# Kernel tuning notes

Hardware: AMD Instinct MI355X
Metric: run time of the kernel (lower is better)

The kernel has to match this reference:

```python
import math
import jax, jax.numpy as jnp
from jax import lax

D_MODEL = 1024
BATCH = 4
SEQ = 4096
DEPTH = 2

GRID_W = 64
CTX_LEN = 256
N_MIXERS = 2
N_ATTN_LAYERS = (DEPTH + 1) // 2
N_SSM_LAYERS = DEPTH // 2
EPS = 1e-6

HEAD_DIM = 64
N_HEADS = D_MODEL // HEAD_DIM
N_KV_HEADS = N_HEADS // 4
Q_PER_KV = N_HEADS // N_KV_HEADS
Q_DIM = N_HEADS * HEAD_DIM
QKV_DIM = (N_HEADS + 2 * N_KV_HEADS) * HEAD_DIM
WINDOW = 128
BLOCK = 128
ROPE_FREQS = HEAD_DIM // 4
ROPE_BASE = 10000.0

D_INNER = 2 * D_MODEL
SSM_HEAD_DIM = 64
SSM_HEADS = D_INNER // SSM_HEAD_DIM
SSM_GROUPS = 8
HEADS_PER_GROUP = SSM_HEADS // SSM_GROUPS
D_STATE = 128
D_CONV = 3
CHUNK = 128
CONV_DIM = D_INNER + 2 * SSM_GROUPS * D_STATE
IN_PROJ_DIM = D_INNER + CONV_DIM + 2 * SSM_HEADS

D_FF = ((8 * D_MODEL // 3 + 255) // 256) * 256


F32 = jnp.float32


def rmsnorm(x, g):
    x32 = x.astype(F32)
    y = x32 * lax.rsqrt(jnp.mean(x32 * x32, axis=-1, keepdims=True) + EPS)
    return (y * g.astype(F32)).astype(x.dtype)


def modulate(x, g, shift, scale):
    return rmsnorm(x, g) * (1 + scale) + shift


def swiglu(h, w_gate, w_up, w_down):
    return (jax.nn.silu(h @ w_gate) * (h @ w_up)) @ w_down


def axial_rope_tables(L):
    rows = L // GRID_W
    row = jnp.repeat(jnp.arange(rows, dtype=F32), GRID_W)
    col = jnp.tile(jnp.arange(GRID_W, dtype=F32), rows)
    inv = ROPE_BASE ** (-jnp.arange(ROPE_FREQS, dtype=F32) / ROPE_FREQS)
    ang = jnp.stack([row, col], axis=-1)[:, :, None] * inv
    return jnp.cos(ang), jnp.sin(ang)


def axial_rope(x, cos, sin):
    xs = x.reshape(x.shape[:-1] + (2, 2, ROPE_FREQS))
    x1, x2 = xs[..., 0, :], xs[..., 1, :]
    c, s = cos[None, :, None], sin[None, :, None]
    out = jnp.stack([x1 * c - x2 * s, x2 * c + x1 * s], axis=-2)
    return out.reshape(x.shape).astype(x.dtype)


def softmax_with_sink(logits, sink):
    full = jnp.concatenate([logits, jnp.broadcast_to(sink, logits.shape[:-1] + (1,))], axis=-1)
    return jax.nn.softmax(full, axis=-1)[..., :-1]


def attention_mixer(h, hc, w_qkv, w_o, sinks, cos, sin, with_ctx_out):
    b, L, _ = h.shape
    C = hc.shape[1]
    q, k, v = jnp.split(h @ w_qkv, [Q_DIM, Q_DIM + N_KV_HEADS * HEAD_DIM], axis=-1)
    q = axial_rope(q.reshape(b, L, N_HEADS, HEAD_DIM), cos, sin)
    k = axial_rope(k.reshape(b, L, N_KV_HEADS, HEAD_DIM), cos, sin)
    v = v.reshape(b, L, N_KV_HEADS, HEAD_DIM)
    q = q.reshape(b, L, N_KV_HEADS, Q_PER_KV, HEAD_DIM)
    kc, vc = jnp.split(hc @ w_qkv[:, Q_DIM:], 2, axis=-1)
    kc = kc.reshape(b, C, N_KV_HEADS, HEAD_DIM)
    vc = vc.reshape(b, C, N_KV_HEADS, HEAD_DIM)
    sink = sinks.astype(F32).reshape(1, N_KV_HEADS, Q_PER_KV, 1, 1)
    scale = HEAD_DIM ** -0.5
    pad = ((0, 0), (BLOCK, BLOCK), (0, 0), (0, 0))
    kp, vp = jnp.pad(k, pad), jnp.pad(v, pad)
    offs_q = jnp.arange(BLOCK)
    offs_k = jnp.arange(3 * BLOCK) - BLOCK

    def block(n):
        start = n * BLOCK
        qb = lax.dynamic_slice_in_dim(q, start, BLOCK, axis=1)
        kb = lax.dynamic_slice_in_dim(kp, start, 3 * BLOCK, axis=1)
        vb = lax.dynamic_slice_in_dim(vp, start, 3 * BLOCK, axis=1)
        q_pos = start + offs_q
        k_pos = start + offs_k
        valid = ((jnp.abs(k_pos[None, :] - q_pos[:, None]) <= WINDOW)
                 & (k_pos >= 0)[None, :] & (k_pos < L)[None, :])
        s_ctx = jnp.einsum('bqgrd,bkgd->bgrqk', qb, kc).astype(F32) * scale
        s_win = jnp.einsum('bqgrd,bkgd->bgrqk', qb, kb).astype(F32) * scale
        s_win = jnp.where(valid, s_win, -jnp.inf)
        p = softmax_with_sink(jnp.concatenate([s_ctx, s_win], axis=-1), sink).astype(v.dtype)
        return (jnp.einsum('bgrqk,bkgd->bqgrd', p[..., :C], vc)
                + jnp.einsum('bgrqk,bkgd->bqgrd', p[..., C:], vb))

    o = lax.map(block, jnp.arange(L // BLOCK))
    o = jnp.moveaxis(o, 0, 1).reshape(b, L, Q_DIM)
    y = o @ w_o
    if not with_ctx_out:
        return y, None
    qc = (hc @ w_qkv[:, :Q_DIM]).reshape(b, C, N_KV_HEADS, Q_PER_KV, HEAD_DIM)
    sc = jnp.einsum('bqgrd,bkgd->bgrqk', qc, kc).astype(F32) * scale
    pc = softmax_with_sink(sc, sink).astype(vc.dtype)
    oc = jnp.einsum('bgrqk,bkgd->bqgrd', pc, vc).reshape(b, C, Q_DIM)
    return y, oc @ w_o


def centred_depthwise_conv(u, w, bias):
    K = w.shape[0]
    out = lax.conv_general_dilated(u, w[:, None, :], window_strides=(1,),
                                   padding=[(K // 2, K // 2)],
                                   dimension_numbers=('NWC', 'WIO', 'NWC'),
                                   feature_group_count=u.shape[-1])
    return out + bias


def ssm_project(u, w_in, conv_w, conv_b, dt_bias):
    b, L, _ = u.shape
    z, xbc, dt = jnp.split(u @ w_in, [D_INNER, D_INNER + CONV_DIM], axis=-1)
    xbc = jax.nn.silu(centred_depthwise_conv(xbc, conv_w, conv_b))
    xs, Bm, Cm = jnp.split(xbc, [D_INNER, D_INNER + SSM_GROUPS * D_STATE], axis=-1)
    dt = jax.nn.softplus(dt.reshape(b, L, 2, SSM_HEADS).astype(F32) + dt_bias.astype(F32))
    return (z,
            xs.reshape(b, L, SSM_GROUPS, HEADS_PER_GROUP, SSM_HEAD_DIM),
            Bm.reshape(b, L, SSM_GROUPS, D_STATE),
            Cm.reshape(b, L, SSM_GROUPS, D_STATE),
            dt.reshape(b, L, 2, SSM_GROUPS, HEADS_PER_GROUP))


def ssd_chunked(xs, dt, A, Bm, Cm, h0):
    b, L, G, HG, P = xs.shape
    nc = L // CHUNK
    x = xs.astype(F32).reshape(b, nc, CHUNK, G, HG, P)
    dt = dt.reshape(b, nc, CHUNK, G, HG)
    Bc = Bm.astype(F32).reshape(b, nc, CHUNK, G, D_STATE)
    Cc = Cm.astype(F32).reshape(b, nc, CHUNK, G, D_STATE)
    cum = jnp.cumsum(jnp.moveaxis(dt * A, 2, -1), axis=-1)
    xdt = x * dt[..., None]
    tri = jnp.tril(jnp.ones((CHUNK, CHUNK), dtype=bool))
    decay = jnp.exp(jnp.where(tri, cum[..., :, None] - cum[..., None, :], -jnp.inf))
    cb = jnp.einsum('bcign,bcjgn->bcgij', Cc, Bc)
    y_diag = jnp.einsum('bcghij,bcjghp->bcighp', cb[:, :, :, None] * decay, xdt)
    to_end = jnp.exp(cum[..., -1:] - cum)
    states = jnp.einsum('bcghj,bcjgn,bcjghp->bcghpn', to_end, Bc, xdt)
    chunk_decay = jnp.exp(cum[..., -1])

    def step(hs, inp):
        s, d = inp
        return d[..., None, None] * hs + s, hs

    h_final, h_start = lax.scan(step, h0.astype(F32),
                                (jnp.moveaxis(states, 1, 0), jnp.moveaxis(chunk_decay, 1, 0)))
    h_start = jnp.moveaxis(h_start, 0, 1)
    y_off = jnp.einsum('bcign,bcghpn,bcghi->bcighp', Cc, h_start, jnp.exp(cum))
    return (y_diag + y_off).reshape(b, L, G, HG, P).astype(xs.dtype), h_final


def ssd_final_state(xs, dt, A, Bm):
    cum = jnp.cumsum(dt * A, axis=1)
    decay = jnp.exp(cum[:, -1:] - cum)
    return jnp.einsum('blgh,blgn,blghp->bghpn', decay * dt, Bm.astype(F32), xs.astype(F32))


def bidirectional_ssd(xs, dt, A, Bm, Cm, h0_fwd, h0_bwd):
    flip = lambda u: jnp.flip(u, axis=1)
    y_f, h_f = ssd_chunked(xs, dt[:, :, 0], A[0], Bm, Cm, h0_fwd)
    y_b, h_b = ssd_chunked(flip(xs), flip(dt[:, :, 1]), A[1], flip(Bm), flip(Cm), h0_bwd)
    return y_f + flip(y_b), h_f, h_b


def ssm_output(y, xs, z, D_skip, norm_g, w_out):
    b, L = y.shape[:2]
    y = y + D_skip.reshape(SSM_GROUPS, HEADS_PER_GROUP)[:, :, None] * xs
    y = y.reshape(b, L, SSM_GROUPS, D_INNER // SSM_GROUPS) * jax.nn.silu(z).reshape(b, L, SSM_GROUPS, -1)
    y = rmsnorm(y, norm_g.reshape(SSM_GROUPS, -1))
    return y.reshape(b, L, D_INNER) @ w_out


def ssm_mixer(h, hc, w_in, conv_w, conv_b, dt_bias, A_log, D_skip, norm_g, w_out, with_ctx_out):
    A = -jnp.exp(A_log.astype(F32)).reshape(2, SSM_GROUPS, HEADS_PER_GROUP)
    zc, xc, Bc, Cc, dtc = ssm_project(hc, w_in, conv_w, conv_b, dt_bias)
    if with_ctx_out:
        zeros = jnp.zeros((hc.shape[0], SSM_GROUPS, HEADS_PER_GROUP, SSM_HEAD_DIM, D_STATE), F32)
        yc, hc_f, hc_b = bidirectional_ssd(xc, dtc, A, Bc, Cc, zeros, zeros)
        out_c = ssm_output(yc, xc, zc, D_skip, norm_g, w_out)
    else:
        hc_f = ssd_final_state(xc, dtc[:, :, 0], A[0], Bc)
        hc_b = ssd_final_state(jnp.flip(xc, 1), jnp.flip(dtc[:, :, 1], 1), A[1], jnp.flip(Bc, 1))
        out_c = None
    z, xs, Bm, Cm, dt = ssm_project(h, w_in, conv_w, conv_b, dt_bias)
    y, _, _ = bidirectional_ssd(xs, dt, A, Bm, Cm, hc_f, hc_b)
    return ssm_output(y, xs, z, D_skip, norm_g, w_out), out_c


def setup_inputs(seed: int = 0) -> dict:
    key = jax.random.key(seed)
    ks = jax.random.split(key, 24)
    nrm = lambda k, shape, s: jax.random.normal(k, shape, F32) * s
    dt_init = jnp.exp(jax.random.uniform(ks[16], (N_SSM_LAYERS, 2, SSM_HEADS), F32,
                                         minval=math.log(1e-3), maxval=math.log(1e-1)))
    return {
        "x": nrm(ks[0], (BATCH, SEQ, D_MODEL), 1.0),
        "c": nrm(ks[1], (BATCH, D_MODEL), 1.0),
        "ctx": nrm(ks[2], (BATCH, CTX_LEN, D_MODEL), 1.0),
        "c_ctx": nrm(ks[3], (D_MODEL,), 1.0),
        "ada_w": nrm(ks[4], (DEPTH, D_MODEL, 6 * D_MODEL), 0.5 * D_MODEL ** -0.5),
        "ada_b": nrm(ks[5], (DEPTH, 6 * D_MODEL), 0.01),
        "norm_mix_g": 1.0 + nrm(ks[6], (DEPTH, D_MODEL), 0.05),
        "norm_ffn_g": 1.0 + nrm(ks[7], (DEPTH, D_MODEL), 0.05),
        "attn_w_qkv": nrm(ks[8], (N_ATTN_LAYERS, D_MODEL, QKV_DIM), D_MODEL ** -0.5),
        "attn_w_o": nrm(ks[9], (N_ATTN_LAYERS, Q_DIM, D_MODEL), Q_DIM ** -0.5),
        "attn_sinks": nrm(ks[10], (N_ATTN_LAYERS, N_HEADS), 1.0),
        "ssm_w_in": nrm(ks[11], (N_SSM_LAYERS, D_MODEL, IN_PROJ_DIM), D_MODEL ** -0.5),
        "ssm_conv_w": nrm(ks[12], (N_SSM_LAYERS, D_CONV, CONV_DIM), D_CONV ** -0.5),
        "ssm_conv_b": nrm(ks[13], (N_SSM_LAYERS, CONV_DIM), 0.01),
        "ssm_dt_bias": dt_init + jnp.log(-jnp.expm1(-dt_init)),
        "ssm_A_log": jnp.log(jax.random.uniform(ks[14], (N_SSM_LAYERS, 2, SSM_HEADS), F32, minval=1.0, maxval=16.0)),
        "ssm_D": 1.0 + nrm(ks[15], (N_SSM_LAYERS, SSM_HEADS), 0.1),
        "ssm_norm_g": 1.0 + nrm(ks[17], (N_SSM_LAYERS, D_INNER), 0.05),
        "ssm_w_out": nrm(ks[18], (N_SSM_LAYERS, D_INNER, D_MODEL), D_INNER ** -0.5),
        "ffn_w_gate": nrm(ks[19], (DEPTH, D_MODEL, D_FF), D_MODEL ** -0.5),
        "ffn_w_up": nrm(ks[20], (DEPTH, D_MODEL, D_FF), D_MODEL ** -0.5),
        "ffn_w_down": nrm(ks[21], (DEPTH, D_FF, D_MODEL), D_FF ** -0.5),
        "final_norm_g": 1.0 + nrm(ks[22], (D_MODEL,), 0.05),
# ... rest of the reference not shown
```

## Files before the change

### kernel.hip

```cpp
#include <hip/hip_runtime.h>
#include <hip/hip_cooperative_groups.h>
#include <cstdio>
#include <cstdint>
namespace cg = cooperative_groups;
namespace pg8 {
#define PG8_LAS __attribute__((address_space(3)))
typedef unsigned short bf16_t;
typedef short bf16x8 __attribute__((ext_vector_type(8)));
typedef float f32x4 __attribute__((ext_vector_type(4)));
typedef unsigned u32x4 __attribute__((ext_vector_type(4)));
constexpr int BM = 256, BK = 64, HALF = 128, HTB = HALF * BK * 2  , STAGE_BYTES = 8 * HTB, NXCD = 8, WGM = 8;

__host__ __device__ __forceinline__ int lds_byte(int r, int c) { const int st = (r >> 4) * 2 + (c >> 5), rr = r & 15, cc = c & 31, ob = rr * 64 + cc * 2; return st * 1024 + (ob ^ (((ob >> 9) & 1) << 5)); }
__host__ __device__ __forceinline__ void stage_rc(int b, int& R, int& C) { const int st = b / 1024, sb = b % 1024, swz = sb ^ (((sb >> 9) & 1) << 5); R = (st >> 1) * 16 + swz / 64; C = (st & 1) * 32 + (swz % 64) / 2; }
__host__ __device__ __forceinline__ int perm32(int rho) { const int n = rho >> 4, i = rho & 15; return 8 * (i >> 2) + 4 * n + (i & 3); }

struct Unit { int pm, pn, pk; };
struct Gemm { const bf16_t* A; const bf16_t* Bt; int M, N, K, ld; };

struct StaticOrder {
    int nM, nN, nwg, G, c;
    __host__ __device__ void init(int M, int N, int G_, int c_) { nM = M / BM; nN = N / BM; nwg = nM * nN; G = G_; c = c_; }
    __host__ __device__ bool next(int i, Unit& u) const {
        const long L = (long)i * G + c; if (L >= nwg) return false;
// ... 645 lines not shown
}
DI void conv_apply(const ConvHalo& hh, bf16_t* X, const float* conv_w, const float* conv_b, int gw, int NGW, int lane) {
#pragma unroll
    for (int k = 0; k < CV_MAXK; ++k) {
        const int item = gw + k * NGW;
        if (item < CV_ITEMS) {
            const int r0 = (item >> 3) * CV_SEG, ch = (item & 7) * 512 + lane * 8;
            bf16_t* xp = X + (size_t)r0 * NXBC + ch;
            u32x4 rows[CV_SEG + 2]; rows[0] = hh.top[k]; rows[CV_SEG + 1] = hh.bot[k];
#pragma unroll
            for (int t = 0; t < CV_SEG; ++t) rows[t + 1] = *(const u32x4*)(xp + (size_t)t * NXBC);
            CW8 c;
            *(f32x4*)&c.w0[0] = *(const f32x4*)(conv_w + ch); *(f32x4*)&c.w0[4] = *(const f32x4*)(conv_w + ch + 4);
            *(f32x4*)&c.w1[0] = *(const f32x4*)(conv_w + 4096 + ch); *(f32x4*)&c.w1[4] = *(const f32x4*)(conv_w + 4096 + ch + 4);
            *(f32x4*)&c.w2[0] = *(const f32x4*)(conv_w + 8192 + ch); *(f32x4*)&c.w2[4] = *(const f32x4*)(conv_w + 8192 + ch + 4);
            *(f32x4*)&c.bs[0] = *(const f32x4*)(conv_b + ch); *(f32x4*)&c.bs[4] = *(const f32x4*)(conv_b + ch + 4);
#pragma unroll
            for (int t = 0; t < CV_SEG; ++t) { float o[8]; conv8(rows[t], rows[t + 1], rows[t + 2], c, o);
                u32x4 pk; pk.x = cvt_pk_bf16(o[0], o[1]); pk.y = cvt_pk_bf16(o[2], o[3]); pk.z = cvt_pk_bf16(o[4], o[5]); pk.w = cvt_pk_bf16(o[6], o[7]);
                *(u32x4*)(xp + (size_t)t * NXBC) = pk; }
        }
    }
}
DI void ssd_chunk(int b, int dir, int st, int& row0, int& seq_lo, int& seq_hi, bool& lat) {
    if (st < 2) { const int c = dir ? 1 - st : st; seq_lo = ML + b * 256; seq_hi = seq_lo + 256; row0 = seq_lo + 128 * c; lat = false; }
    else { const int ck = dir ? 33 - st : st - 2; seq_lo = b * SEQ; seq_hi = seq_lo + SEQ; row0 = seq_lo + 128 * ck; lat = true; }
}
DI u32x4 ld_row(const bf16_t* XBC, int grow, int seq_lo, int seq_hi, int ch) {
    u32x4 v = (u32x4){0u, 0u, 0u, 0u}; if (grow >= seq_lo && grow < seq_hi) v = *(const u32x4*)(XBC + (size_t)grow * NXBC + ch); return v;
}
DI void ssd_scan(LAS float* AR, int w, int lane, int dir, float d0, float d1, float A) {
    const int t0 = 2 * lane; const float a0 = d0 * A, a1 = d1 * A, s2 = a0 + a1; float incl = s2;
#pragma unroll
    for (int o = 1; o < 64; o <<= 1) { const float v = __shfl_up(incl, o); if (lane >= o) incl += v; }
    const float tot = __shfl(incl, 63);
    if (w == 0) {
        const float c0 = incl - s2 + a0, c1 = incl;
        const float cr = __shfl(c1, (lane & ~7) | 7);
        *(LAS f32x2*)(AR + t0) = (f32x2){c0, c1}; *(LAS f32x2*)(AR + 256 + t0) = (f32x2){d0, d1};
        *(LAS f32x2*)(AR + 768 + t0) = (f32x2){__expf(cr - c0) * d0, __expf(cr - c1) * d1};
        if (dir == 0) { *(LAS f32x2*)(AR + 512 + t0) = (f32x2){__expf(tot - c0) * d0, __expf(tot - c1) * d1}; *(LAS f32x2*)(AR + 640 + t0) = (f32x2){__expf(c0), __expf(c1)}; if (lane == 0) AR[1024] = __expf(tot); }
    } else {
        const float c0 = tot - (incl - s2), c1 = c0 - a0;
        const float cr = __shfl(c0, lane & ~7);
        *(LAS f32x2*)(AR + 128 + t0) = (f32x2){c0, c1}; *(LAS f32x2*)(AR + 384 + t0) = (f32x2){d0, d1};
        *(LAS f32x2*)(AR + 896 + t0) = (f32x2){__expf(cr - c0) * d0, __expf(cr - c1) * d1};
        if (dir == 1) { *(LAS f32x2*)(AR + 512 + t0) = (f32x2){__expf(tot - c0) * d0, __expf(tot - c1) * d1}; *(LAS f32x2*)(AR + 640 + t0) = (f32x2){__expf(c0), __expf(c1)}; if (lane == 0) AR[1024] = __expf(tot); }
    }
}
DI void ssd_phase(LAS unsigned char* lds, const bf16_t* XBC, const float* DT, bf16_t* Y, const float* conv_w, const float* conv_b, const float* A_log, const float* Dsk, int vcu, int G) {
    const int tid = threadIdx.x, lane = tid & 63, w = __builtin_amdgcn_readfirstlane(tid >> 6), fr = lane & 15, fq = lane >> 4, qq = (lane & 15) >> 2, pp = lane & 3;
    const int chgrp = tid & 15, rb = tid >> 4, chg = tid & 3, tx = tid >> 2;
    for (int u = vcu; u < 256; u += G) {
        const int b = u >> 6, g = (u >> 3) & 7, hd = g * 4 + ((u >> 1) & 3), ph = u & 1;
        const float Af = -__expf(A_log[hd]), Ab = -__expf(A_log[32 + hd]), Dv = Dsk[hd];
        const int xch = hd * 64 + ph * 32;
        const int chB = 2048 + g * 128 + chgrp * 8, chC = chB + 1024, chX = xch + chg * 8;
        __syncthreads();
        for (int dir = 0; dir < 2; ++dir) {
            f32x4 H[2]; H[0] = (f32x4){0.f, 0.f, 0.f, 0.f}; H[1] = H[0];
            const float Aw = w == 0 ? Af : Ab; const int dcol = (w == 0 ? 0 : 32) + hd;
            int row0, seq_lo, seq_hi; bool lat;
            ssd_chunk(b, dir, 0, row0, seq_lo, seq_hi, lat);
            u32x4 vB[4], vC[4], vX; u32x2 yold[2]; yold[0] = (u32x2){0u, 0u}; yold[1] = yold[0];
            u32x2 ypend[2]; ypend[0] = yold[0]; ypend[1] = yold[0]; bf16_t* ypp = nullptr;
#pragma unroll
            for (int q = 0; q < 4; ++q) { vB[q] = *(const u32x4*)(XBC + (size_t)(row0 + 4 * rb + q) * NXBC + chB); vC[q] = *(const u32x4*)(XBC + (size_t)(row0 + 4 * rb + q) * NXBC + chC); }
            vX = *(const u32x4*)(XBC + (size_t)(row0 + tx) * NXBC + chX);
            __syncthreads();
            if (w < 2) { const float* dp = DT + (size_t)(row0 + 2 * lane) * 64 + dcol; ssd_scan((LAS float*)(lds + S_AR), w, lane, dir, dp[0], dp[64], Aw); }
            for (int st = 0; st < 34; ++st) {
                LAS float* AR = (LAS float*)(lds + S_AR + (st & 1) * AR_BYTES);
                LAS float* CF = AR; LAS float* CBK = AR + 128; LAS float* DTF = AR + 256; LAS float* DTB = AR + 384; LAS float* WST = AR + 512; LAS float* ECUM = AR + 640;
                const bool need_diag = lat && dir == 0; const bool curlat = lat; const int currow0 = row0;
                __syncthreads();
#pragma unroll
                for (int pt = 0; pt < 2; ++pt)
#pragma unroll
                    for (int jj = 0; jj < 4; ++jj) *(LAS bf16_t*)(lds + S_HB + (16 * pt + 4 * fq + jj) * 272 + (16 * w + fr) * 2) = (bf16_t)(cvt_pk_bf16(H[pt][jj], 0.f) & 0xffffu);
                const float ws_ = WST[tx];
#pragma unroll
                for (int q = 0; q < 4; ++q) { *(LAS u32x4*)(lds + S_BM + (4 * rb + q) * 272 + chgrp * 16) = vB[q]; *(LAS u32x4*)(lds + S_CM + (4 * rb + q) * 272 + chgrp * 16) = vC[q]; }
                { *(LAS u32x4*)(lds + S_XS + tx * 80 + chg * 16) = vX;
                    u32x4 pk; pk.x = cvt_pk_bf16(bflo(vX.x) * ws_, bfhi(vX.x) * ws_); pk.y = cvt_pk_bf16(bflo(vX.y) * ws_, bfhi(vX.y) * ws_);
                    pk.z = cvt_pk_bf16(bflo(vX.z) * ws_, bfhi(vX.z) * ws_); pk.w = cvt_pk_bf16(bflo(vX.w) * ws_, bfhi(vX.w) * ws_);
                    *(LAS u32x4*)(lds + S_XW + tx * 80 + chg * 16) = pk; }
                __syncthreads();
                const int il = 16 * w + fr;
                const u32x2 ycur0 = yold[0], ycur1 = yold[1];
                float dn0 = 0.f, dn1 = 0.f;
                if (ypp) { *(u32x2*)ypp = ypend[0]; *(u32x2*)(ypp + 16) = ypend[1]; ypp = nullptr; }
                if (st + 1 < 34) {
                    ssd_chunk(b, dir, st + 1, row0, seq_lo, seq_hi, lat);
#pragma unroll
                    for (int q = 0; q < 4; ++q) { vB[q] = *(const u32x4*)(XBC + (size_t)(row0 + 4 * rb + q) * NXBC + chB); vC[q] = *(const u32x4*)(XBC + (size_t)(row0 + 4 * rb + q) * NXBC + chC); }
                    vX = *(const u32x4*)(XBC + (size_t)(row0 + tx) * NXBC + chX);
                    if (w < 2) { const float* dp = DT + (size_t)(row0 + 2 * lane) * 64 + dcol; dn0 = dp[0]; dn1 = dp[64]; }
                    if (dir == 1 && lat) { const bf16_t* yp = Y + (size_t)(row0 + il) * DIN + xch + 4 * fq; yold[0] = *(const u32x2*)yp; yold[1] = *(const u32x2*)(yp + 16); }
                }
                bf16x8 cfr[4];
#pragma unroll
                for (int ks = 0; ks < 4; ++ks) cfr[ks] = *(const LAS bf16x8*)(lds + S_CM + il * 272 + (32 * ks + 8 * fq) * 2);
                f32x4 yacc[2]; yacc[0] = (f32x4){0.f, 0.f, 0.f, 0.f}; yacc[1] = yacc[0];
                if (need_diag) {
                    const float cfi = CF[il], cbi = CBK[il];
                    bf16x8 mfr[4];
                    f32x4 ga[8];
#pragma unroll
                    for (int jt = 0; jt < 8; ++jt) ga[jt] = (f32x4){0.f, 0.f, 0.f, 0.f};
#pragma unroll
                    for (int ks = 0; ks < 4; ++ks) {
                        bf16x8 bfr[8];
#pragma unroll
                        for (int jt = 0; jt < 8; ++jt) bfr[jt] = *(const LAS bf16x8*)(lds + S_BM + (16 * jt + fr) * 272 + (32 * ks + 8 * fq) * 2);
#pragma unroll
                        for (int jt = 0; jt < 8; ++jt) ga[jt] = MFMA16(bfr[jt], cfr[ks], ga[jt]);
                    }
                    LAS float* E2F = AR + 768; LAS float* E2B = AR + 896;
#pragma unroll
                    for (int uu = 0; uu < 4; ++uu) {
                        float val[8];
#pragma unroll
                        for (int hf = 0; hf < 2; ++hf) {
                            const int jt = 2 * uu + hf;
                            const int j0 = 16 * jt + 4 * fq;
                            if (jt < w) {
                                const float e1 = __expf(cfi - CF[16 * jt + 15]); const f32x4 e2 = *(const LAS f32x4*)(E2F + j0);
#pragma unroll
                                for (int jj = 0; jj < 4; ++jj) val[hf * 4 + jj] = ga[jt][jj] * (e1 * e2[jj]);
                            } else if (jt > w) {
                                const float e1 = __expf(cbi - CBK[16 * jt]); const f32x4 e2 = *(const LAS f32x4*)(E2B + j0);
#pragma unroll
                                for (int jj = 0; jj < 4; ++jj) val[hf * 4 + jj] = ga[jt][jj] * (e1 * e2[jj]);
                            } else {
                                const f32x4 cfj = *(const LAS f32x4*)(CF + j0), cbj = *(const LAS f32x4*)(CBK + j0), dfj = *(const LAS f32x4*)(DTF + j0), dbj = *(const LAS f32x4*)(DTB + j0);
#pragma unroll
                                for (int jj = 0; jj < 4; ++jj) { const int j = j0 + jj;
                                    const float mf = (j <= il) ? __expf(fminf(cfi - cfj[jj], 0.f)) * dfj[jj] : 0.f;
                                    const float mb = (j >= il) ? __expf(fminf(cbi - cbj[jj], 0.f)) * dbj[jj] : 0.f;
                                    val[hf * 4 + jj] = ga[jt][jj] * (mf + mb); }
                            }
                        }
                        mfr[uu] = pack8(val[0], val[1], val[2], val[3], val[4], val[5], val[6], val[7]);
                    }
                    bf16x8 xfr[2][4];
#pragma unroll
                    for (int pt = 0; pt < 2; ++pt)
#pragma unroll
                        for (int uu = 0; uu < 4; ++uu) {
                            const s16x4 lo = tr4(lds + S_XS + (32 * uu + 4 * fq + qq) * 80 + pt * 32 + pp * 8), hi = tr4(lds + S_XS + (32 * uu + 16 + 4 * fq + qq) * 80 + pt * 32 + pp * 8);
                            xfr[pt][uu] = __builtin_shufflevector(lo, hi, 0, 1, 2, 3, 4, 5, 6, 7);
                        }
#pragma unroll
                    for (int uu = 0; uu < 4; ++uu)
#pragma unroll
                        for (int pt = 0; pt < 2; ++pt) yacc[pt] = MFMA16(xfr[pt][uu], mfr[uu], yacc[pt]);
                }
                if (curlat) {
                    const float ec = ECUM[il];
#pragma unroll
                    for (int pt = 0; pt < 2; ++pt) {
                        f32x4 oa = (f32x4){0.f, 0.f, 0.f, 0.f};
                        bf16x8 hfr[4];
#pragma unroll
                        for (int ks = 0; ks < 4; ++ks) hfr[ks] = *(const LAS bf16x8*)(lds + S_HB + (16 * pt + fr) * 272 + (32 * ks + 8 * fq) * 2);
#pragma unroll
                        for (int ks = 0; ks < 4; ++ks) oa = MFMA16(hfr[ks], cfr[ks], oa);
                        f32x4 yv = yacc[pt] + oa * ec;
                        if (dir == 0) { const u32x2 xv = *(const LAS u32x2*)(lds + S_XS + il * 80 + (16 * pt + 4 * fq) * 2);
                            yv[0] += Dv * bflo(xv.x); yv[1] += Dv * bfhi(xv.x); yv[2] += Dv * bflo(xv.y); yv[3] += Dv * bfhi(xv.y); }
                        else { const u32x2 old = pt == 0 ? ycur0 : ycur1; yv[0] += bflo(old.x); yv[1] += bfhi(old.x); yv[2] += bflo(old.y); yv[3] += bfhi(old.y); }
                        u32x2 o; o.x = cvt_pk_bf16(yv[0], yv[1]); o.y = cvt_pk_bf16(yv[2], yv[3]); ypend[pt] = o;
                    }
                    ypp = Y + (size_t)(currow0 + il) * DIN + xch + 4 * fq;
                }
                { const float dec = AR[1024]; H[0] = H[0] * dec; H[1] = H[1] * dec; }
                {
                    bf16x8 bq[4], xq[2][4];
#pragma unroll
                    for (int ks = 0; ks < 4; ++ks) {
                        const s16x4 blo = tr4(lds + S_BM + (32 * ks + 8 * fq + qq) * 272 + w * 32 + pp * 8), bhi = tr4(lds + S_BM + (32 * ks + 8 * fq + 4 + qq) * 272 + w * 32 + pp * 8);
                        bq[ks] = __builtin_shufflevector(blo, bhi, 0, 1, 2, 3, 4, 5, 6, 7);
#pragma unroll
                        for (int pt = 0; pt < 2; ++pt) {
                            const s16x4 lo = tr4(lds + S_XW + (32 * ks + 8 * fq + qq) * 80 + pt * 32 + pp * 8), hi = tr4(lds + S_XW + (32 * ks + 8 * fq + 4 + qq) * 80 + pt * 32 + pp * 8);
                            xq[pt][ks] = __builtin_shufflevector(lo, hi, 0, 1, 2, 3, 4, 5, 6, 7);
                        }
                    }
#pragma unroll
                    for (int ks = 0; ks < 4; ++ks)
#pragma unroll
                        for (int pt = 0; pt < 2; ++pt) H[pt] = MFMA16(xq[pt][ks], bq[ks], H[pt]);
                }
                if (st + 1 < 34 && w < 2) ssd_scan((LAS float*)(lds + S_AR + ((st + 1) & 1) * AR_BYTES), w, lane, dir, dn0, dn1, Aw);
            }
            if (ypp) { *(u32x2*)ypp = ypend[0]; *(u32x2*)(ypp + 16) = ypend[1]; }
        }
        __syncthreads();
    }
}

#define XB_TMO      128
#define XB_XCNT(j)  (256  + 64 * (j))
#define XB_XSUB(j)  (1280 + 64 * (j))
#define XB_XGEN(j)  (2304 + 64 * (j))
#define XB_TOP      3328
#define XB_TOPGEN   3392
#define XCD_BAR_WORDS 3456
#define XB_SPIN_CAP (1u << 18)

__device__ __forceinline__ unsigned xb_ld(unsigned* p)              { return __hip_atomic_load(p, __ATOMIC_RELAXED, __HIP_MEMORY_SCOPE_AGENT); }
__device__ __forceinline__ unsigned xb_add(unsigned* p, unsigned v) { return __hip_atomic_fetch_add(p, v, __ATOMIC_RELAXED, __HIP_MEMORY_SCOPE_AGENT); }
__device__ __forceinline__ unsigned xb_xcc_id() { return (unsigned)__builtin_amdgcn_s_getreg((3 << 11) | 20) & 0xFu; }
#define XB_SPIN(cond, bar) do { unsigned _sp = 0; while (cond) { __builtin_amdgcn_s_sleep(1); \
    if ((++_sp & 255u) == 0u) { if (xb_ld(&(bar)[XB_TMO])) break; if (_sp > XB_SPIN_CAP) { atomicAdd(&(bar)[XB_TMO], 1u); break; } } } } while (0)

struct XcdBarrier {
    unsigned* bar; unsigned x;
    volatile LAS unsigned* st;
};
// ... 27 lines not shown
        if (nloc == 0u) { xcd_barrier_complete(bar, b.x, nloc, nx); b.st[0] = nloc; b.st[1] = nx; }
        const unsigned old = xb_add(&bar[XB_XSUB(b.x)], 1u);
        const unsigned gen = old / nloc;
        if (old + 1u == (gen + 1u) * nloc) {
            __builtin_amdgcn_fence(__ATOMIC_RELEASE, "agent");
            asm volatile("s_waitcnt vmcnt(0)" ::: "memory");
            const unsigned og = xb_add(&bar[XB_TOP], 1u);
            const unsigned tg = og / nx;
            if (og + 1u == (tg + 1u) * nx) xb_add(&bar[XB_TOPGEN], 1u);
            else XB_SPIN(xb_ld(&bar[XB_TOPGEN]) == tg, bar);
            __builtin_amdgcn_fence(__ATOMIC_ACQUIRE, "agent");
            xb_add(&bar[XB_XGEN(b.x)], 1u);
            asm volatile("s_waitcnt vmcnt(0)" ::: "memory");
        } else {
            XB_SPIN(xb_ld(&bar[XB_XGEN(b.x)]) == gen, bar);
            __builtin_amdgcn_fence(__ATOMIC_ACQUIRE, "agent");
            asm volatile("s_waitcnt vmcnt(0)" ::: "memory");
        }
    }
    __syncthreads();
}

constexpr int NPHASE = 18;
#define REP_ATT 1
#define REP_SSD 1
#define REP_GEMM 1
#define REP_NORM 1
#define XSYNC 0
#ifndef PHMASK
#define PHMASK 0x3ffff
#endif
#define PHON(k) ((PHMASK >> (k)) & 1)
template <bool COOP>
__global__ void __launch_bounds__(512) mega(Params P) {
    extern __shared__ __attribute__((aligned(16))) unsigned char lds_raw[];
    LAS unsigned char* lds = (LAS unsigned char*)lds_raw;
    const int tid = threadIdx.x, lane = tid & 63, wave = __builtin_amdgcn_readfirstlane(tid >> 6);
    const int G = gridDim.x; const int bx = blockIdx.x; const int vcu = (G % 8 == 0) ? (bx % 8) * (G / 8) + bx / 8 : bx;
    const int gw = vcu * 8 + wave, NGW = G * 8;
    unsigned char* ws = P.ws;
#define MOD ((float*)(P.ws + WS_MOD))
#define rope ((const float*)(P.ws + WS_ROPE))
#define CTXR ((float*)(P.ws + WS_CTXR))
#define HN ((bf16_t*)(P.ws + WS_HN))
#define DTb ((float*)(P.ws + WS_DT))
#define x_in (P.in[0])
// ... 25 lines not shown
    if (IN(2)) {
        pg8::Gemm gm{HN, (const bf16_t*)(ws + WS_WQKV), MT, 1536, 1024, 1024}; pg8::StaticOrder S; S.init(MT, 1536, G, bx);
        EpiQKV E{(bf16_t*)(ws + WS_Q), (bf16_t*)(ws + WS_K), (bf16_t*)(ws + WS_VT), rope};
        for (int rep = 0; rep < REP_GEMM; ++rep) pg8::gemm_phase<EpiQKV, pg8::StaticOrder, true, true>(lds, gm, S, E); SYNC(2);
    }
    if (IN(3)) { for (int rep = 0; rep < REP_ATT; ++rep) attn_phase(lds, (const bf16_t*)(ws + WS_Q), HN, (const bf16_t*)(ws + WS_K), (const bf16_t*)(ws + WS_VT), P.in[10], vcu, G); SYNC(3); }
    RES_PH(4, WS_HN, WS_WO, ML, 1024, x_in, ctx_in, 2048)
    RESCTX_PH(4, WS_HN, WS_WO, 1024, 4)
    NORM_PH(5, 0, true, xo, ctx_in, MT, 4, 2048)
    SWI_PH(6, WS_GU0, WS_HB0, MT)
    RES_PH(7, WS_HB0, WS_DN0, ML, DFF, xo, CTXR, 5120)
    RESCTX_PH(7, WS_HB0, WS_DN0, DFF, 11)
    NORM_PH(8, 1, false, xo, CTXR, MT, 11, 5120)
    if (IN(9)) {
        pg8::Gemm gm{HN, (const bf16_t*)(ws + WS_WXBC), MT, NXBCP, 1024, 1024}; pg8::StaticOrder S; S.init(MT, NXBCP, G, bx);
        EpiXbc E{(bf16_t*)(ws + WS_XBC), DTb, P.in[14]};
        for (int rep = 0; rep < REP_GEMM; ++rep) pg8::gemm_phase<EpiXbc, pg8::StaticOrder, true, true>(lds, gm, S, E); SYNC(9);
    }
    if (IN(10)) {
        { ConvHalo hh; conv_capture(hh, (const bf16_t*)(ws + WS_XBC), gw, NGW, lane);
          xcd_barrier(xb);
          conv_apply(hh, (bf16_t*)(ws + WS_XBC), P.in[12], P.in[13], gw, NGW, lane);
          xcd_barrier(xb); }
        for (int rep = 0; rep < REP_SSD; ++rep) ssd_phase(lds, (const bf16_t*)(ws + WS_XBC), DTb, (bf16_t*)(ws + WS_Y), P.in[12], P.in[13], P.in[15], P.in[16], vcu, G); SYNC(10); }
    if (IN(11)) {
        pg8::Gemm gm{HN, (const bf16_t*)(ws + WS_WZ), ML, DIN, 1024, 1024}; pg8::StaticOrder S; S.init(ML, DIN, G, bx);
        EpiZ E{(bf16_t*)(ws + WS_Y), P.in[17], (LAS float*)(lds + 132096)};
        pg8::gemm_phase<EpiZ, pg8::StaticOrder, true, true>(lds, gm, S, E); SYNC(11);
    }
    RES_PH(13, WS_Y, WS_WOUT, ML, DIN, xo, CTXR, 5 * 6144 + 2048)
    if (IN(14)) phase_conv_ffn1(P, lds, vcu, G);
    NORM_PH(14, 1, true, xo, CTXR, ML, 0, 0)
    SWI_PH(15, WS_GU1, WS_HB1, ML)
    RES_PH(16, WS_HB1, WS_DN1, ML, DFF, xo, CTXR, 5 * 6144 + 5120)
    if (IN(17)) { final_norm_phase(xo, P.in[22], gw, NGW, lane); }
}

extern "C" void kernel_launch(void* const* d_in, const int* in_sizes, int n_in, void* d_out, int out_size, void* d_ws, size_t ws_size, hipStream_t stream) {
    static int grid = 0;
    if (grid == 0) {
        if (n_in != 23 || out_size != ML * DM || ws_size < WS_END) { fprintf(stderr, "kernel_launch: unexpected shapes (n_in %d out %d ws %zu)\n", n_in, out_size, ws_size); grid = -1; return; }
        int dev = 0, cus = 0, per_cu = 0;
        (void)hipGetDevice(&dev); (void)hipDeviceGetAttribute(&cus, hipDeviceAttributeMultiprocessorCount, dev);
        (void)hipFuncSetAttribute((const void*)mega<true>, hipFuncAttributeMaxDynamicSharedMemorySize, LDS_BYTES);
        (void)hipOccupancyMaxActiveBlocksPerMultiprocessor(&per_cu, (const void*)mega<true>, 512, LDS_BYTES);
        if (per_cu < 1) fprintf(stderr, "kernel_launch: occupancy query says %d blocks/CU\n", per_cu);
        (void)hipGetLastError();
// ... 14 lines not shown
```

Baseline: 1.651 ms.

## Run both SSD scan directions concurrently in split wave groups with 64-token chunks

```diff
diff --git a/kernel.hip b/kernel.hip
--- a/kernel.hip
+++ b/kernel.hip
@@ -691,180 +691,183 @@
         }
     }
 }
-DI void ssd_chunk(int b, int dir, int st, int& row0, int& seq_lo, int& seq_hi, bool& lat) {
-    if (st < 2) { const int c = dir ? 1 - st : st; seq_lo = ML + b * 256; seq_hi = seq_lo + 256; row0 = seq_lo + 128 * c; lat = false; }
-    else { const int ck = dir ? 33 - st : st - 2; seq_lo = b * SEQ; seq_hi = seq_lo + SEQ; row0 = seq_lo + 128 * ck; lat = true; }
-}
-DI u32x4 ld_row(const bf16_t* XBC, int grow, int seq_lo, int seq_hi, int ch) {
-    u32x4 v = (u32x4){0u, 0u, 0u, 0u}; if (grow >= seq_lo && grow < seq_hi) v = *(const u32x4*)(XBC + (size_t)grow * NXBC + ch); return v;
-}
-DI void ssd_scan(LAS float* AR, int w, int lane, int dir, float d0, float d1, float A) {
-    const int t0 = 2 * lane; const float a0 = d0 * A, a1 = d1 * A, s2 = a0 + a1; float incl = s2;
+constexpr int G_BM = 0, G_CM = 17408, G_XS = 34816, G_XW = 39936, G_HB = 45056, G_AR = 53760, G_ARB = 2176, G_SZ = 58368;
+DI void ssd_chunk64(int b, int dir, int st, int& row0, bool& lat, int& kk) {
+    if (st < 4) { const int c = dir ? 3 - st : st; row0 = ML + b * 256 + 64 * c; lat = false; kk = 0; }
+    else { kk = dir ? 67 - st : st - 4; row0 = b * SEQ + 64 * kk; lat = true; }
+}
+DI void ssd_scan64(LAS float* AR, bool fwdarr, bool own, int lane, float d, float A) {
+    const float a = d * A; float incl = a;
 #pragma unroll
     for (int o = 1; o < 64; o <<= 1) { const float v = __shfl_up(incl, o); if (lane >= o) incl += v; }
     const float tot = __shfl(incl, 63);
-    if (w == 0) {
-        const float c0 = incl - s2 + a0, c1 = incl;
-        const float cr = __shfl(c1, (lane & ~7) | 7);
-        *(LAS f32x2*)(AR + t0) = (f32x2){c0, c1}; *(LAS f32x2*)(AR + 256 + t0) = (f32x2){d0, d1};
-        *(LAS f32x2*)(AR + 768 + t0) = (f32x2){__expf(cr - c0) * d0, __expf(cr - c1) * d1};
-        if (dir == 0) { *(LAS f32x2*)(AR + 512 + t0) = (f32x2){__expf(tot - c0) * d0, __expf(tot - c1) * d1}; *(LAS f32x2*)(AR + 640 + t0) = (f32x2){__expf(c0), __expf(c1)}; if (lane == 0) AR[1024] = __expf(tot); }
+    if (fwdarr) {
+        const float c = incl; const float cr = __shfl(c, (lane & ~15) | 15);
+        AR[lane] = c; AR[128 + lane] = d; AR[384 + lane] = __expf(cr - c) * d;
+        if (own) { AR[256 + lane] = __expf(tot - c) * d; AR[320 + lane] = __expf(c); if (lane == 0) AR[512] = __expf(tot); }
     } else {
-        const float c0 = tot - (incl - s2), c1 = c0 - a0;
-        const float cr = __shfl(c0, lane & ~7);
-        *(LAS f32x2*)(AR + 128 + t0) = (f32x2){c0, c1}; *(LAS f32x2*)(AR + 384 + t0) = (f32x2){d0, d1};
-        *(LAS f32x2*)(AR + 896 + t0) = (f32x2){__expf(cr - c0) * d0, __expf(cr - c1) * d1};
-        if (dir == 1) { *(LAS f32x2*)(AR + 512 + t0) = (f32x2){__expf(tot - c0) * d0, __expf(tot - c1) * d1}; *(LAS f32x2*)(AR + 640 + t0) = (f32x2){__expf(c0), __expf(c1)}; if (lane == 0) AR[1024] = __expf(tot); }
-    }
-}
-DI void ssd_phase(LAS unsigned char* lds, const bf16_t* XBC, const float* DT, bf16_t* Y, const float* conv_w, const float* conv_b, const float* A_log, const float* Dsk, int vcu, int G) {
+        const float c = tot - (incl - a); const float cr = __shfl(c, lane & ~15);
+        AR[64 + lane] = c; AR[192 + lane] = d; AR[448 + lane] = __expf(cr - c) * d;
+        if (own) { AR[256 + lane] = __expf(tot - c) * d; AR[320 + lane] = __expf(c); if (lane == 0) AR[512] = __expf(tot); }
+    }
+}
+DI void ssd_phase(LAS unsigned char* lds0, const bf16_t* XBC, const float* DT, bf16_t* Y, const float* A_log, const float* Dsk, int vcu, int G) {
     const int tid = threadIdx.x, lane = tid & 63, w = __builtin_amdgcn_readfirstlane(tid >> 6), fr = lane & 15, fq = lane >> 4, qq = (lane & 15) >> 2, pp = lane & 3;
-    const int chgrp = tid & 15, rb = tid >> 4, chg = tid & 3, tx = tid >> 2;
+    const int dir = w >> 2, wl = w & 3, gtid = tid & 255;
+    LAS unsigned char* lds = lds0 + dir * G_SZ;
+    const int chgrp = gtid & 15, rb = gtid >> 4, chg = gtid & 3, tx = gtid >> 2;
+    const bool scanF = (dir == 0 && wl == 0), scanB = (dir == 0 && wl == 1) || (dir == 1 && wl == 0), scanner = scanF || scanB;
     for (int u = vcu; u < 256; u += G) {
         const int b = u >> 6, g = (u >> 3) & 7, hd = g * 4 + ((u >> 1) & 3), ph = u & 1;
         const float Af = -__expf(A_log[hd]), Ab = -__expf(A_log[32 + hd]), Dv = Dsk[hd];
         const int xch = hd * 64 + ph * 32;
         const int chB = 2048 + g * 128 + chgrp * 8, chC = chB + 1024, chX = xch + chg * 8;
+        const float Aw = scanF ? Af : Ab; const int dcol = (scanF ? 0 : 32) + hd;
+        f32x4 H[2][2];
+#pragma unroll
+        for (int pt = 0; pt < 2; ++pt) { H[pt][0] = (f32x4){0.f, 0.f, 0.f, 0.f}; H[pt][1] = H[pt][0]; }
+        int row0, kk; bool lat;
+        ssd_chunk64(b, dir, 0, row0, lat, kk);
+        u32x4 vB[4], vC[4], vX;
+#pragma unroll
+        for (int q = 0; q < 4; ++q) { vB[q] = *(const u32x4*)(XBC + (size_t)(row0 + 4 * rb + q) * NXBC + chB); vC[q] = *(const u32x4*)(XBC + (size_t)(row0 + 4 * rb + q) * NXBC + chC); }
+        vX = *(const u32x4*)(XBC + (size_t)(row0 + tx) * NXBC + chX);
         __syncthreads();
-        for (int dir = 0; dir < 2; ++dir) {
-            f32x4 H[2]; H[0] = (f32x4){0.f, 0.f, 0.f, 0.f}; H[1] = H[0];
-            const float Aw = w == 0 ? Af : Ab; const int dcol = (w == 0 ? 0 : 32) + hd;
-            int row0, seq_lo, seq_hi; bool lat;
-            ssd_chunk(b, dir, 0, row0, seq_lo, seq_hi, lat);
-            u32x4 vB[4], vC[4], vX; u32x2 yold[2]; yold[0] = (u32x2){0u, 0u}; yold[1] = yold[0];
-            u32x2 ypend[2]; ypend[0] = yold[0]; ypend[1] = yold[0]; bf16_t* ypp = nullptr;
-#pragma unroll
-            for (int q = 0; q < 4; ++q) { vB[q] = *(const u32x4*)(XBC + (size_t)(row0 + 4 * rb + q) * NXBC + chB); vC[q] = *(const u32x4*)(XBC + (size_t)(row0 + 4 * rb + q) * NXBC + chC); }
-            vX = *(const u32x4*)(XBC + (size_t)(row0 + tx) * NXBC + chX);
+        if (scanner) ssd_scan64((LAS float*)(lds + G_AR), scanF, (dir == 0) == scanF, lane, DT[(size_t)(row0 + lane) * 64 + dcol], Aw);
+        for (int st = 0; st < 68; ++st) {
+            LAS float* AR = (LAS float*)(lds + G_AR + (st & 1) * G_ARB);
+            LAS float* CF = AR; LAS float* CBK = AR + 64; LAS float* DTF = AR + 128; LAS float* DTB = AR + 192; LAS float* WST = AR + 256; LAS float* ECUM = AR + 320; LAS float* E2F = AR + 384; LAS float* E2B = AR + 448;
+            const bool curlat = lat, need_diag = lat && dir == 0; const int currow0 = row0;
+            const bool first = dir == 0 ? kk <= 31 : kk >= 32;
+            asm volatile("s_waitcnt vmcnt(0)" ::: "memory");
             __syncthreads();
-            if (w < 2) { const float* dp = DT + (size_t)(row0 + 2 * lane) * 64 + dcol; ssd_scan((LAS float*)(lds + S_AR), w, lane, dir, dp[0], dp[64], Aw); }
-            for (int st = 0; st < 34; ++st) {
-                LAS float* AR = (LAS float*)(lds + S_AR + (st & 1) * AR_BYTES);
-                LAS float* CF = AR; LAS float* CBK = AR + 128; LAS float* DTF = AR + 256; LAS float* DTB = AR + 384; LAS float* WST = AR + 512; LAS float* ECUM = AR + 640;
-                const bool need_diag = lat && dir == 0; const bool curlat = lat; const int currow0 = row0;
-                __syncthreads();
-#pragma unroll
-                for (int pt = 0; pt < 2; ++pt)
-#pragma unroll
-                    for (int jj = 0; jj < 4; ++jj) *(LAS bf16_t*)(lds + S_HB + (16 * pt + 4 * fq + jj) * 272 + (16 * w + fr) * 2) = (bf16_t)(cvt_pk_bf16(H[pt][jj], 0.f) & 0xffffu);
-                const float ws_ = WST[tx];
-#pragma unroll
-                for (int q = 0; q < 4; ++q) { *(LAS u32x4*)(lds + S_BM + (4 * rb + q) * 272 + chgrp * 16) = vB[q]; *(LAS u32x4*)(lds + S_CM + (4 * rb + q) * 272 + chgrp * 16) = vC[q]; }
-                { *(LAS u32x4*)(lds + S_XS + tx * 80 + chg * 16) = vX;
-                    u32x4 pk; pk.x = cvt_pk_bf16(bflo(vX.x) * ws_, bfhi(vX.x) * ws_); pk.y = cvt_pk_bf16(bflo(vX.y) * ws_, bfhi(vX.y) * ws_);
-                    pk.z = cvt_pk_bf16(bflo(vX.z) * ws_, bfhi(vX.z) * ws_); pk.w = cvt_pk_bf16(bflo(vX.w) * ws_, bfhi(vX.w) * ws_);
-                    *(LAS u32x4*)(lds + S_XW + tx * 80 + chg * 16) = pk; }
-                __syncthreads();
-                const int il = 16 * w + fr;
-                const u32x2 ycur0 = yold[0], ycur1 = yold[1];
-                float dn0 = 0.f, dn1 = 0.f;
-                if (ypp) { *(u32x2*)ypp = ypend[0]; *(u32x2*)(ypp + 16) = ypend[1]; ypp = nullptr; }
-                if (st + 1 < 34) {
-                    ssd_chunk(b, dir, st + 1, row0, seq_lo, seq_hi, lat);
-#pragma unroll
-                    for (int q = 0; q < 4; ++q) { vB[q] = *(const u32x4*)(XBC + (size_t)(row0 + 4 * rb + q) * NXBC + chB); vC[q] = *(const u32x4*)(XBC + (size_t)(row0 + 4 * rb + q) * NXBC + chC); }
-                    vX = *(const u32x4*)(XBC + (size_t)(row0 + tx) * NXBC + chX);
-                    if (w < 2) { const float* dp = DT + (size_t)(row0 + 2 * lane) * 64 + dcol; dn0 = dp[0]; dn1 = dp[64]; }
-                    if (dir == 1 && lat) { const bf16_t* yp = Y + (size_t)(row0 + il) * DIN + xch + 4 * fq; yold[0] = *(const u32x2*)yp; yold[1] = *(const u32x2*)(yp + 16); }
+#pragma unroll
+            for (int pt = 0; pt < 2; ++pt)
+#pragma unroll
+                for (int n2 = 0; n2 < 2; ++n2)
+#pragma unroll
+                    for (int jj = 0; jj < 4; ++jj) *(LAS bf16_t*)(lds + G_HB + (16 * pt + 4 * fq + jj) * 272 + (16 * (2 * wl + n2) + fr) * 2) = (bf16_t)(cvt_pk_bf16(H[pt][n2][jj], 0.f) & 0xffffu);
+            const float ws_ = WST[tx];
+#pragma unroll
+            for (int q = 0; q < 4; ++q) { *(LAS u32x4*)(lds + G_BM + (4 * rb + q) * 272 + chgrp * 16) = vB[q]; *(LAS u32x4*)(lds + G_CM + (4 * rb + q) * 272 + chgrp * 16) = vC[q]; }
+            { *(LAS u32x4*)(lds + G_XS + tx * 80 + chg * 16) = vX;
+                u32x4 pk; pk.x = cvt_pk_bf16(bflo(vX.x) * ws_, bfhi(vX.x) * ws_); pk.y = cvt_pk_bf16(bflo(vX.y) * ws_, bfhi(vX.y) * ws_);
+                pk.z = cvt_pk_bf16(bflo(vX.z) * ws_, bfhi(vX.z) * ws_); pk.w = cvt_pk_bf16(bflo(vX.w) * ws_, bfhi(vX.w) * ws_);
+                *(LAS u32x4*)(lds + G_XW + tx * 80 + chg * 16) = pk; }
+            __syncthreads();
+            const int il = 16 * wl + fr;
+            u32x2 yo0 = (u32x2){0u, 0u}, yo1 = yo0;
+            if (curlat && !first) { const bf16_t* yp = Y + (size_t)(currow0 + il) * DIN + xch + 4 * fq; yo0 = *(const u32x2*)yp; yo1 = *(const u32x2*)(yp + 16); }
+            float dn = 0.f;
+            if (st + 1 < 68) {
+                ssd_chunk64(b, dir, st + 1, row0, lat, kk);
+#pragma unroll
+                for (int q = 0; q < 4; ++q) { vB[q] = *(const u32x4*)(XBC + (size_t)(row0 + 4 * rb + q) * NXBC + chB); vC[q] = *(const u32x4*)(XBC + (size_t)(row0 + 4 * rb + q) * NXBC + chC); }
+                vX = *(const u32x4*)(XBC + (size_t)(row0 + tx) * NXBC + chX);
+                if (scanner) dn = DT[(size_t)(row0 + lane) * 64 + dcol];
+            }
+            bf16x8 cfr[4];
+#pragma unroll
+            for (int ks = 0; ks < 4; ++ks) cfr[ks] = *(const LAS bf16x8*)(lds + G_CM + il * 272 + (32 * ks + 8 * fq) * 2);
+            f32x4 yacc[2]; yacc[0] = (f32x4){0.f, 0.f, 0.f, 0.f}; yacc[1] = yacc[0];
+            if (need_diag) {
+                const float cfi = CF[il], cbi = CBK[il];
+                f32x4 ga[4];
+#pragma unroll
+                for (int jt = 0; jt < 4; ++jt) ga[jt] = (f32x4){0.f, 0.f, 0.f, 0.f};
+#pragma unroll
+                for (int ks = 0; ks < 4; ++ks) {
+                    bf16x8 bfr[4];
+#pragma unroll
+                    for (int jt = 0; jt < 4; ++jt) bfr[jt] = *(const LAS bf16x8*)(lds + G_BM + (16 * jt + fr) * 272 + (32 * ks + 8 * fq) * 2);
+#pragma unroll
+                    for (int jt = 0; jt < 4; ++jt) ga[jt] = MFMA16(bfr[jt], cfr[ks], ga[jt]);
                 }
-                bf16x8 cfr[4];
-#pragma unroll
-                for (int ks = 0; ks < 4; ++ks) cfr[ks] = *(const LAS bf16x8*)(lds + S_CM + il * 272 + (32 * ks + 8 * fq) * 2);
-                f32x4 yacc[2]; yacc[0] = (f32x4){0.f, 0.f, 0.f, 0.f}; yacc[1] = yacc[0];
-                if (need_diag) {
-                    const float cfi = CF[il], cbi = CBK[il];
-                    bf16x8 mfr[4];
-                    f32x4 ga[8];
-#pragma unroll
-                    for (int jt = 0; jt < 8; ++jt) ga[jt] = (f32x4){0.f, 0.f, 0.f, 0.f};
-#pragma unroll
-                    for (int ks = 0; ks < 4; ++ks) {
-                        bf16x8 bfr[8];
-#pragma unroll
-                        for (int jt = 0; jt < 8; ++jt) bfr[jt] = *(const LAS bf16x8*)(lds + S_BM + (16 * jt + fr) * 272 + (32 * ks + 8 * fq) * 2);
-#pragma unroll
-                        for (int jt = 0; jt < 8; ++jt) ga[jt] = MFMA16(bfr[jt], cfr[ks], ga[jt]);
-                    }
-                    LAS float* E2F = AR + 768; LAS float* E2B = AR + 896;
-#pragma unroll
-                    for (int uu = 0; uu < 4; ++uu) {
-                        float val[8];
-#pragma unroll
-                        for (int hf = 0; hf < 2; ++hf) {
-                            const int jt = 2 * uu + hf;
-                            const int j0 = 16 * jt + 4 * fq;
-                            if (jt < w) {
-                                const float e1 = __expf(cfi - CF[16 * jt + 15]); const f32x4 e2 = *(const LAS f32x4*)(E2F + j0);
-#pragma unroll
-                                for (int jj = 0; jj < 4; ++jj) val[hf * 4 + jj] = ga[jt][jj] * (e1 * e2[jj]);
-                            } else if (jt > w) {
-                                const float e1 = __expf(cbi - CBK[16 * jt]); const f32x4 e2 = *(const LAS f32x4*)(E2B + j0);
-#pragma unroll
-                                for (int jj = 0; jj < 4; ++jj) val[hf * 4 + jj] = ga[jt][jj] * (e1 * e2[jj]);
-                            } else {
-                                const f32x4 cfj = *(const LAS f32x4*)(CF + j0), cbj = *(const LAS f32x4*)(CBK + j0), dfj = *(const LAS f32x4*)(DTF + j0), dbj = *(const LAS f32x4*)(DTB + j0);
-#pragma unroll
-                                for (int jj = 0; jj < 4; ++jj) { const int j = j0 + jj;
-                                    const float mf = (j <= il) ? __expf(fminf(cfi - cfj[jj], 0.f)) * dfj[jj] : 0.f;
-                                    const float mb = (j >= il) ? __expf(fminf(cbi - cbj[jj], 0.f)) * dbj[jj] : 0.f;
-                                    val[hf * 4 + jj] = ga[jt][jj] * (mf + mb); }
-                            }
-                        }
-                        mfr[uu] = pack8(val[0], val[1], val[2], val[3], val[4], val[5], val[6], val[7]);
-                    }
-                    bf16x8 xfr[2][4];
-#pragma unroll
-                    for (int pt = 0; pt < 2; ++pt)
-#pragma unroll
-                        for (int uu = 0; uu < 4; ++uu) {
-                            const s16x4 lo = tr4(lds + S_XS + (32 * uu + 4 * fq + qq) * 80 + pt * 32 + pp * 8), hi = tr4(lds + S_XS + (32 * uu + 16 + 4 * fq + qq) * 80 + pt * 32 + pp * 8);
-                            xfr[pt][uu] = __builtin_shufflevector(lo, hi, 0, 1, 2, 3, 4, 5, 6, 7);
-                        }
-#pragma unroll
-                    for (int uu = 0; uu < 4; ++uu)
-#pragma unroll
-                        for (int pt = 0; pt < 2; ++pt) yacc[pt] = MFMA16(xfr[pt][uu], mfr[uu], yacc[pt]);
-                }
-                if (curlat) {
-                    const float ec = ECUM[il];
-#pragma unroll
-                    for (int pt = 0; pt < 2; ++pt) {
-                        f32x4 oa = (f32x4){0.f, 0.f, 0.f, 0.f};
-                        bf16x8 hfr[4];
-#pragma unroll
-                        for (int ks = 0; ks < 4; ++ks) hfr[ks] = *(const LAS bf16x8*)(lds + S_HB + (16 * pt + fr) * 272 + (32 * ks + 8 * fq) * 2);
-#pragma unroll
-                        for (int ks = 0; ks < 4; ++ks) oa = MFMA16(hfr[ks], cfr[ks], oa);
-                        f32x4 yv = yacc[pt] + oa * ec;
-                        if (dir == 0) { const u32x2 xv = *(const LAS u32x2*)(lds + S_XS + il * 80 + (16 * pt + 4 * fq) * 2);
-                            yv[0] += Dv * bflo(xv.x); yv[1] += Dv * bfhi(xv.x); yv[2] += Dv * bflo(xv.y); yv[3] += Dv * bfhi(xv.y); }
-                        else { const u32x2 old = pt == 0 ? ycur0 : ycur1; yv[0] += bflo(old.x); yv[1] += bfhi(old.x); yv[2] += bflo(old.y); yv[3] += bfhi(old.y); }
-                        u32x2 o; o.x = cvt_pk_bf16(yv[0], yv[1]); o.y = cvt_pk_bf16(yv[2], yv[3]); ypend[pt] = o;
-                    }
-                    ypp = Y + (size_t)(currow0 + il) * DIN + xch + 4 * fq;
-                }
-                { const float dec = AR[1024]; H[0] = H[0] * dec; H[1] = H[1] * dec; }
-                {
-                    bf16x8 bq[4], xq[2][4];
-#pragma unroll
-                    for (int ks = 0; ks < 4; ++ks) {
-                        const s16x4 blo = tr4(lds + S_BM + (32 * ks + 8 * fq + qq) * 272 + w * 32 + pp * 8), bhi = tr4(lds + S_BM + (32 * ks + 8 * fq + 4 + qq) * 272 + w * 32 + pp * 8);
-                        bq[ks] = __builtin_shufflevector(blo, bhi, 0, 1, 2, 3, 4, 5, 6, 7);
-#pragma unroll
-                        for (int pt = 0; pt < 2; ++pt) {
-                            const s16x4 lo = tr4(lds + S_XW + (32 * ks + 8 * fq + qq) * 80 + pt * 32 + pp * 8), hi = tr4(lds + S_XW + (32 * ks + 8 * fq + 4 + qq) * 80 + pt * 32 + pp * 8);
-                            xq[pt][ks] = __builtin_shufflevector(lo, hi, 0, 1, 2, 3, 4, 5, 6, 7);
+                bf16x8 mfr[2];
+#pragma unroll
+                for (int uu = 0; uu < 2; ++uu) {
+                    float val[8];
+#pragma unroll
+                    for (int hf = 0; hf < 2; ++hf) {
+                        const int jt = 2 * uu + hf; const int j0 = 16 * jt + 4 * fq;
+                        if (jt < wl) {
+                            const float e1 = __expf(cfi - CF[16 * jt + 15]); const f32x4 e2 = *(const LAS f32x4*)(E2F + j0);
+#pragma unroll
+                            for (int jj = 0; jj < 4; ++jj) val[hf * 4 + jj] = ga[jt][jj] * (e1 * e2[jj]);
+                        } else if (jt > wl) {
+                            const float e1 = __expf(cbi - CBK[16 * jt]); const f32x4 e2 = *(const LAS f32x4*)(E2B + j0);
+#pragma unroll
+                            for (int jj = 0; jj < 4; ++jj) val[hf * 4 + jj] = ga[jt][jj] * (e1 * e2[jj]);
+                        } else {
+                            const f32x4 cfj = *(const LAS f32x4*)(CF + j0), cbj = *(const LAS f32x4*)(CBK + j0), dfj = *(const LAS f32x4*)(DTF + j0), dbj = *(const LAS f32x4*)(DTB + j0);
+#pragma unroll
+                            for (int jj = 0; jj < 4; ++jj) { const int j = j0 + jj;
+                                const float mf = (j <= il) ? __expf(fminf(cfi - cfj[jj], 0.f)) * dfj[jj] : 0.f;
+                                const float mb = (j >= il) ? __expf(fminf(cbi - cbj[jj], 0.f)) * dbj[jj] : 0.f;
+                                val[hf * 4 + jj] = ga[jt][jj] * (mf + mb); }
                         }
                     }
-#pragma unroll
-                    for (int ks = 0; ks < 4; ++ks)
-#pragma unroll
-                        for (int pt = 0; pt < 2; ++pt) H[pt] = MFMA16(xq[pt][ks], bq[ks], H[pt]);
+                    mfr[uu] = pack8(val[0], val[1], val[2], val[3], val[4], val[5], val[6], val[7]);
                 }
-                if (st + 1 < 34 && w < 2) ssd_scan((LAS float*)(lds + S_AR + ((st + 1) & 1) * AR_BYTES), w, lane, dir, dn0, dn1, Aw);
-            }
-            if (ypp) { *(u32x2*)ypp = ypend[0]; *(u32x2*)(ypp + 16) = ypend[1]; }
+                bf16x8 xfr[2][2];
+#pragma unroll
+                for (int pt = 0; pt < 2; ++pt)
+#pragma unroll
+                    for (int uu = 0; uu < 2; ++uu) {
+                        const s16x4 lo = tr4(lds + G_XS + (32 * uu + 4 * fq + qq) * 80 + pt * 32 + pp * 8), hi = tr4(lds + G_XS + (32 * uu + 16 + 4 * fq + qq) * 80 + pt * 32 + pp * 8);
+                        xfr[pt][uu] = __builtin_shufflevector(lo, hi, 0, 1, 2, 3, 4, 5, 6, 7);
+                    }
+#pragma unroll
+                for (int uu = 0; uu < 2; ++uu)
+#pragma unroll
+                    for (int pt = 0; pt < 2; ++pt) yacc[pt] = MFMA16(xfr[pt][uu], mfr[uu], yacc[pt]);
+            }
+            if (curlat) {
+                const float ec = ECUM[il];
+#pragma unroll
+                for (int pt = 0; pt < 2; ++pt) {
+                    f32x4 oa = (f32x4){0.f, 0.f, 0.f, 0.f};
+                    bf16x8 hfr[4];
+#pragma unroll
+                    for (int ks = 0; ks < 4; ++ks) hfr[ks] = *(const LAS bf16x8*)(lds + G_HB + (16 * pt + fr) * 272 + (32 * ks + 8 * fq) * 2);
+#pragma unroll
+                    for (int ks = 0; ks < 4; ++ks) oa = MFMA16(hfr[ks], cfr[ks], oa);
+                    f32x4 yv = yacc[pt] + oa * ec;
+                    if (dir == 0) { const u32x2 xv = *(const LAS u32x2*)(lds + G_XS + il * 80 + (16 * pt + 4 * fq) * 2);
+                        yv[0] += Dv * bflo(xv.x); yv[1] += Dv * bfhi(xv.x); yv[2] += Dv * bflo(xv.y); yv[3] += Dv * bfhi(xv.y); }
+                    if (!first) { const u32x2 old = pt == 0 ? yo0 : yo1; yv[0] += bflo(old.x); yv[1] += bfhi(old.x); yv[2] += bflo(old.y); yv[3] += bfhi(old.y); }
+                    u32x2 o; o.x = cvt_pk_bf16(yv[0], yv[1]); o.y = cvt_pk_bf16(yv[2], yv[3]);
+                    *(u32x2*)(Y + (size_t)(currow0 + il) * DIN + xch + 16 * pt + 4 * fq) = o;
+                }
+            }
+            { const float dec = AR[512];
+#pragma unroll
+              for (int pt = 0; pt < 2; ++pt) { H[pt][0] = H[pt][0] * dec; H[pt][1] = H[pt][1] * dec; } }
+            {
+                bf16x8 bq[2][2], xq[2][2];
+#pragma unroll
+                for (int ks = 0; ks < 2; ++ks) {
+#pragma unroll
+                    for (int n2 = 0; n2 < 2; ++n2) {
+                        const s16x4 blo = tr4(lds + G_BM + (32 * ks + 8 * fq + qq) * 272 + (2 * wl + n2) * 32 + pp * 8), bhi = tr4(lds + G_BM + (32 * ks + 8 * fq + 4 + qq) * 272 + (2 * wl + n2) * 32 + pp * 8);
+                        bq[n2][ks] = __builtin_shufflevector(blo, bhi, 0, 1, 2, 3, 4, 5, 6, 7);
+                    }
+#pragma unroll
+                    for (int pt = 0; pt < 2; ++pt) {
+                        const s16x4 lo = tr4(lds + G_XW + (32 * ks + 8 * fq + qq) * 80 + pt * 32 + pp * 8), hi = tr4(lds + G_XW + (32 * ks + 8 * fq + 4 + qq) * 80 + pt * 32 + pp * 8);
+                        xq[pt][ks] = __builtin_shufflevector(lo, hi, 0, 1, 2, 3, 4, 5, 6, 7);
+                    }
+                }
+#pragma unroll
+                for (int ks = 0; ks < 2; ++ks)
+#pragma unroll
+                    for (int pt = 0; pt < 2; ++pt)
+#pragma unroll
+                        for (int n2 = 0; n2 < 2; ++n2) H[pt][n2] = MFMA16(xq[pt][ks], bq[n2][ks], H[pt][n2]);
+            }
+            if (st + 1 < 68 && scanner) ssd_scan64((LAS float*)(lds + G_AR + ((st + 1) & 1) * G_ARB), scanF, (dir == 0) == scanF, lane, dn, Aw);
         }
+        asm volatile("s_waitcnt vmcnt(0)" ::: "memory");
         __syncthreads();
     }
 }
@@ -938,6 +941,8 @@
 }
 
 constexpr int NPHASE = 18;
+#define DUPMASK 0x4
+#define DUP(k) ((DUPMASK >> (k)) & 1)
 #define REP_ATT 1
 #define REP_SSD 1
 #define REP_GEMM 1
@@ -1009,7 +1014,7 @@
           xcd_barrier(xb);
           conv_apply(hh, (bf16_t*)(ws + WS_XBC), P.in[12], P.in[13], gw, NGW, lane);
           xcd_barrier(xb); }
-        for (int rep = 0; rep < REP_SSD; ++rep) ssd_phase(lds, (const bf16_t*)(ws + WS_XBC), DTb, (bf16_t*)(ws + WS_Y), P.in[12], P.in[13], P.in[15], P.in[16], vcu, G); SYNC(10); }
+        for (int rep = 0; rep < REP_SSD; ++rep) ssd_phase(lds, (const bf16_t*)(ws + WS_XBC), DTb, (bf16_t*)(ws + WS_Y), P.in[15], P.in[16], vcu, G); SYNC(10); }
     if (IN(11)) {
         pg8::Gemm gm{HN, (const bf16_t*)(ws + WS_WZ), ML, DIN, 1024, 1024}; pg8::StaticOrder S; S.init(ML, DIN, G, bx);
         EpiZ E{(bf16_t*)(ws + WS_Y), P.in[17], (LAS float*)(lds + 132096)};
```

Result: no change. 1.623 ms (-1.7%).
